# Kernel tuning notes

Measured on AMD Instinct MI355X. Metric: run time of the kernel, lower is better.

The kernel has to match this reference:

```python
"""One inference step of a streaming hybrid encoder layer stack (Hymba-style parallel head groups).

Each layer: sandwich RMSNorm around two sub-layers.
  mixing sub-layer: one combined input projection whose columns are partitioned into
    group A (short gated convolution, LFM2 style): y_a = B * dwconv3(C * h)
    group B (gated DeltaNet, Qwen3-Next style): causal short conv (width 4) + SiLU on q/k/v,
      L2-normalised q/k, per-head decay g = -exp(A_log)*softplus(a + dt_bias), beta = sigmoid(b),
      gated delta rule computed with a chunked WY form (exact per-token recurrence),
      per-head gated RMSNorm with SiLU(z) output gate.
    Group outputs are concatenated and mapped by one output projection.
  channel sub-layer: gated MLP with a causal depthwise width-3 conv on the gate branch
    between the up-projection and the SiLU activation.
16 learned meta tokens are prepended to every new stream (group i) and dropped from y_prompt.

Inputs:
  x_prompt       (BATCH, SEQ, D_MODEL)
  x_sample       (DEC_BATCH, DEC_SEQ, D_MODEL)
  state_conv_a   (DEPTH, DEC_BATCH, 2, CONV_WIDTH)          last 2 inputs of mixer-A conv
  state_gdn_conv (DEPTH, DEC_BATCH, 3, 2*GDN_QK + GDN_V)   last 3 pre-conv q|k|v rows
  state_gdn      (DEPTH, DEC_BATCH, N_GDN_HEADS, GDN_DK, GDN_DV)  delta-rule matrix state
  state_ffn_conv (DEPTH, DEC_BATCH, 2, D_FF)               last 2 up-projected gate rows
  weights (leading DEPTH axis except meta_tokens (N_META, D_MODEL)).
Outputs (tuple):
  y_prompt (BATCH, SEQ, D_MODEL), y_sample (DEC_BATCH, DEC_SEQ, D_MODEL),
  new_conv_a_prompt (DEPTH, BATCH, 2, CONV_WIDTH), new_gdn_conv_prompt (DEPTH, BATCH, 3, 3072),
  new_gdn_prompt (DEPTH, BATCH, N_GDN_HEADS, GDN_DK, GDN_DV), new_ffn_conv_prompt (DEPTH, BATCH, 2, D_FF),
  new_conv_a_sample, new_gdn_conv_sample, new_gdn_sample, new_ffn_conv_sample (same, leading DEC_BATCH).
"""
import jax, jax.numpy as jnp
from jax import lax
import numpy as np

D_MODEL = 2048
BATCH = 4
SEQ = 4096
DEPTH = 1
DEC_BATCH = 8
DEC_SEQ = 16

CHUNK = 64
N_META = 16
CONV_WIDTH = 1024
SHORTCONV_K = 3
N_GDN_HEADS = 8
GDN_DK = 128
GDN_DV = 128
GDN_QK = N_GDN_HEADS * GDN_DK
GDN_V = N_GDN_HEADS * GDN_DV
GDN_CONV_K = 4
QKV_WIDTH = 2 * GDN_QK + GDN_V
MIX_WIDTH = CONV_WIDTH + GDN_V
D_FF = 5632
FFN_CONV_K = 3
EPS = 1e-6
SPLITS = list(np.cumsum([CONV_WIDTH, CONV_WIDTH, CONV_WIDTH, QKV_WIDTH, GDN_V, N_GDN_HEADS]))
IN_COLS = 3 * CONV_WIDTH + QKV_WIDTH + GDN_V + 2 * N_GDN_HEADS


def rms_norm(x, g):
    xf = x.astype(jnp.float32)
    y = xf * lax.rsqrt(jnp.mean(xf * xf, -1, keepdims=True) + EPS)
    return y * g.astype(jnp.float32)


def l2norm(x):
    return x * lax.rsqrt(jnp.sum(x * x, -1, keepdims=True) + EPS)


def causal_dwconv(x, hist, w):
    K = w.shape[0]
    T = x.shape[1]
    xp = jnp.concatenate([hist.astype(x.dtype), x], axis=1)
    y = sum(xp[:, j:j + T] * w[j] for j in range(K))
    return y, xp[:, -(K - 1):]


def gated_delta_chunked(q, k, v, g, beta, S0):
    Bn, T, H, dk = q.shape
    dv = v.shape[-1]
    n = T // CHUNK

    def to_chunks(a):
        return a.reshape(Bn, n, CHUNK, H, *a.shape[3:]).swapaxes(2, 3)

    qc, kc, vc, gc, bc = map(to_chunks, (q, k, v, g, beta))
    gcum = jnp.cumsum(gc, axis=-1)
    idx = jnp.arange(CHUNK)
    lower_incl = idx[:, None] >= idx[None, :]
    strict = idx[:, None] > idx[None, :]
    diff = gcum[..., :, None] - gcum[..., None, :]
    decay_mat = jnp.exp(jnp.where(lower_incl, diff, -jnp.inf))
    kb = kc * bc[..., None]
    M = jnp.einsum('bnhid,bnhjd->bnhij', kb, kc) * jnp.where(strict, decay_mat, 0.0)
    A = jnp.eye(CHUNK, dtype=jnp.float32) + M
    rhs = jnp.concatenate([vc * bc[..., None], kb * jnp.exp(gcum)[..., None]], axis=-1)
    sol = lax.linalg.triangular_solve(A, rhs, left_side=True, lower=True, unit_diagonal=True)
    u, w = sol[..., :dv], sol[..., dv:]
    attn_in = jnp.einsum('bnhid,bnhjd->bnhij', qc, kc) * decay_mat

    def step(S, xs):
        qn, kn, un, wn, gn, an = xs
        v_new = un - jnp.einsum('bhld,bhde->bhle', wn, S)
        o = (jnp.einsum('bhld,bhde->bhle', qn * jnp.exp(gn)[..., None], S)
             + jnp.einsum('bhij,bhje->bhie', an, v_new))
        g_last = gn[..., -1:]
        S = (S * jnp.exp(g_last)[..., None]
             + jnp.einsum('bhld,bhle->bhde', kn * jnp.exp(g_last - gn)[..., None], v_new))
        return S, o

    xs = tuple(jnp.moveaxis(a, 1, 0) for a in (qc, kc, u, w, gcum, attn_in))
    S, o = lax.scan(step, S0, xs)
    o = jnp.moveaxis(o, 0, 1).swapaxes(2, 3).reshape(Bn, T, H, dv)
    return o, S


def gdn_run(q, k, v, g, beta, S0, front):
    T = q.shape[1]
    back = (-(T + front)) % CHUNK

    def pad(a):
        return jnp.pad(a, [(0, 0), (front, back)] + [(0, 0)] * (a.ndim - 2))

    o, S = gated_delta_chunked(pad(q), pad(k), pad(v), pad(g), pad(beta), S0)
    return o[:, front:front + T], S


def layer_forward(x, hist_a, hist_qkv, S0, hist_ffn, front,
                  g_pre_mix, w_in, w_conv_a, g_norm_a, w_conv_gdn, a_log, dt_bias,
                  g_norm_gdn, w_out, g_post_mix, g_pre_ffn, w_up, w_conv_ffn, w_down, g_post_ffn):
    Bn, T, _ = x.shape
    dt = x.dtype
    h = rms_norm(x, g_pre_mix).astype(dt)
    proj = h @ w_in
    a_h, a_c, a_b, qkv, z, b_logit, a_logit = jnp.split(proj, SPLITS, axis=-1)
    conv_a, new_hist_a = causal_dwconv(a_c * a_h, hist_a, w_conv_a)
    y_a = rms_norm(a_b * conv_a, g_norm_a)
    qkv_c, new_hist_qkv = causal_dwconv(qkv, hist_qkv, w_conv_gdn)
    qkv_c = jax.nn.silu(qkv_c.astype(jnp.float32))
    q, k, v = jnp.split(qkv_c, [GDN_QK, 2 * GDN_QK], axis=-1)
    q = l2norm(q.reshape(Bn, T, N_GDN_HEADS, GDN_DK)) * (GDN_DK ** -0.5)
    k = l2norm(k.reshape(Bn, T, N_GDN_HEADS, GDN_DK))
    v = v.reshape(Bn, T, N_GDN_HEADS, GDN_DV)
    beta = jax.nn.sigmoid(b_logit.astype(jnp.float32))
    g = -jnp.exp(a_log.astype(jnp.float32)) * jax.nn.softplus(
        a_logit.astype(jnp.float32) + dt_bias.astype(jnp.float32))
    o, S = gdn_run(q, k, v, g, beta, S0.astype(jnp.float32), front)
    zf = z.astype(jnp.float32).reshape(Bn, T, N_GDN_HEADS, GDN_DV)
    y_b = (rms_norm(o, g_norm_gdn) * jax.nn.silu(zf)).reshape(Bn, T, GDN_V)
    mix = jnp.concatenate([y_a, y_b], axis=-1).astype(dt) @ w_out
    x = x + rms_norm(mix, g_post_mix).astype(dt)
    h2 = rms_norm(x, g_pre_ffn).astype(dt)
    up_g, up_v = jnp.split(h2 @ w_up, [D_FF], axis=-1)
    up_gc, new_hist_ffn = causal_dwconv(up_g, hist_ffn, w_conv_ffn)
    f = (jax.nn.silu(up_gc) * up_v) @ w_down
    x = x + rms_norm(f, g_post_ffn).astype(dt)
    return x, (new_hist_a, new_hist_qkv, S.astype(dt), new_hist_ffn)


def run_stack(x, states, front, weights):
    new = []
    for l in range(DEPTH):
        x, st = layer_forward(x, *states[l], front, *(w[l] for w in weights))
        new.append(st)
    stacked = tuple(jnp.stack([s[i] for s in new]) for i in range(4))
    return x, stacked


def setup_inputs(seed: int = 0) -> dict:
    key = jax.random.key(seed)
    ks = jax.random.split(key, 24)
    f32 = jnp.float32
    nrm = lambda k, s, sc: jax.random.normal(k, s, f32) * sc
    gain = lambda k, n: 1.0 + 0.05 * jax.random.normal(k, (DEPTH, n), f32)
    dt0 = jnp.exp(jax.random.uniform(ks[20], (DEPTH, N_GDN_HEADS), f32, np.log(1e-3), np.log(1e-1)))
    return {
        "x_prompt": nrm(ks[0], (BATCH, SEQ, D_MODEL), 1.0),
        "x_sample": nrm(ks[1], (DEC_BATCH, DEC_SEQ, D_MODEL), 1.0),
        "state_conv_a": nrm(ks[2], (DEPTH, DEC_BATCH, SHORTCONV_K - 1, CONV_WIDTH), 1.0),
        "state_gdn_conv": nrm(ks[3], (DEPTH, DEC_BATCH, GDN_CONV_K - 1, QKV_WIDTH), 1.0),
        "state_gdn": nrm(ks[4], (DEPTH, DEC_BATCH, N_GDN_HEADS, GDN_DK, GDN_DV), GDN_DK ** -0.5),
        "state_ffn_conv": nrm(ks[5], (DEPTH, DEC_BATCH, FFN_CONV_K - 1, D_FF), 1.0),
        "meta_tokens": nrm(ks[6], (N_META, D_MODEL), 1.0),
        "g_pre_mix": gain(ks[7], D_MODEL),
        "w_in": nrm(ks[8], (DEPTH, D_MODEL, IN_COLS), D_MODEL ** -0.5),
        "w_conv_a": nrm(ks[9], (DEPTH, SHORTCONV_K, CONV_WIDTH), SHORTCONV_K ** -0.5),
        "g_norm_a": gain(ks[10], CONV_WIDTH),
        "w_conv_gdn": nrm(ks[11], (DEPTH, GDN_CONV_K, QKV_WIDTH), GDN_CONV_K ** -0.5),
        "a_log": jnp.log(jax.random.uniform(ks[12], (DEPTH, N_GDN_HEADS), f32, 1.0, 16.0)),
        "dt_bias": jnp.log(jnp.expm1(dt0)),
        "g_norm_gdn": gain(ks[13], GDN_DV),
        "w_out": nrm(ks[14], (DEPTH, MIX_WIDTH, D_MODEL), MIX_WIDTH ** -0.5),
        "g_post_mix": gain(ks[15], D_MODEL),
        "g_pre_ffn": gain(ks[16], D_MODEL),
        "w_up": nrm(ks[17], (DEPTH, D_MODEL, 2 * D_FF), D_MODEL ** -0.5),
        "w_conv_ffn": nrm(ks[18], (DEPTH, FFN_CONV_K, D_FF), FFN_CONV_K ** -0.5),
        "w_down": nrm(ks[19], (DEPTH, D_FF, D_MODEL), D_FF ** -0.5),
        "g_post_ffn": gain(ks[21], D_MODEL),
    }


def reference(x_prompt, x_sample, state_conv_a, state_gdn_conv, state_gdn, state_ffn_conv,
              meta_tokens, g_pre_mix, w_in, w_conv_a, g_norm_a, w_conv_gdn, a_log, dt_bias,
              g_norm_gdn, w_out, g_post_mix, g_pre_ffn, w_up, w_conv_ffn, w_down, g_post_ffn):
    weights = (g_pre_mix, w_in, w_conv_a, g_norm_a, w_conv_gdn, a_log, dt_bias, g_norm_gdn,
               w_out, g_post_mix, g_pre_ffn, w_up, w_conv_ffn, w_down, g_post_ffn)
    dt = x_prompt.dtype
    meta = jnp.broadcast_to(meta_tokens.astype(dt)[None], (BATCH, N_META, D_MODEL))
    xp = jnp.concatenate([meta, x_prompt], axis=1)
    zero_states = [(jnp.zeros((BATCH, SHORTCONV_K - 1, CONV_WIDTH), dt),
                    jnp.zeros((BATCH, GDN_CONV_K - 1, QKV_WIDTH), dt),
                    jnp.zeros((BATCH, N_GDN_HEADS, GDN_DK, GDN_DV), jnp.float32),
                    jnp.zeros((BATCH, FFN_CONV_K - 1, D_FF), dt)) for _ in range(DEPTH)]
    yp, (nca_p, ngc_p, ngd_p, nfc_p) = run_stack(xp, zero_states, CHUNK - N_META, weights)
    y_prompt = yp[:, N_META:]
    samp_states = [(state_conv_a[l], state_gdn_conv[l], state_gdn[l], state_ffn_conv[l])
                   for l in range(DEPTH)]
    y_sample, (nca_s, ngc_s, ngd_s, nfc_s) = run_stack(x_sample, samp_states, 0, weights)
    return (y_prompt, y_sample, nca_p, ngc_p, ngd_p, nfc_p, nca_s, ngc_s, ngd_s, nfc_s)
```

## Files before the change

### kernel.hip

```cpp
#include <hip/hip_runtime.h>
#include <hip/hip_cooperative_groups.h>
#include <cstdio>
#include <cstdint>
namespace cg = cooperative_groups;

#define LAS __attribute__((address_space(3)))
typedef unsigned short bf16_t;
typedef short bf16x8 __attribute__((ext_vector_type(8)));
typedef float f32x4 __attribute__((ext_vector_type(4)));
typedef unsigned u32x4 __attribute__((ext_vector_type(4)));
typedef unsigned u32x2 __attribute__((ext_vector_type(2)));

constexpr int DM = 2048, NPT = 4112  , ROWS_P = 4 * NPT  , ROWS_V = ROWS_P + 128  , T_PAD = 16640;
constexpr int DFF = 5632, INC = 7184;
constexpr int NITEM_P = 4 * 8 * 65, NITEM = NITEM_P + 64;
constexpr float EPS = 1e-6f;
constexpr size_t O_YP = 0, O_YS = 33554432, O_NCA_P = 33816576, O_NGC_P = 33824768, O_NGD_P = 33861632, O_NFC_P = 34385920,
                 O_NCA_S = 34430976, O_NGC_S = 34447360, O_NGD_S = 34521088, O_NFC_S = 35569664, O_END = 35659776;
constexpr size_t MiB = 1u << 20;
constexpr size_t WS_PART = 1 * MiB;
constexpr size_t WS_EGL = 3 * MiB + 512 * 1024;
constexpr size_t WS_WIN = 4 * MiB;
constexpr size_t WS_WDOWN = 4 * MiB;
constexpr size_t WS_WOUT = 33 * MiB;
// ... 211 lines not shown
            }
    }
};
struct EpiFinal {
    static constexpr bool PERM = false;
    float* yout; const bf16_t* x1; const float* g; float* xbuf; unsigned* cnt; LAS float* ex;
    __device__ __forceinline__ void operator()(const f32x4 (&acc)[2][2][4][2], const Unit& u, int wr, int wc, int fr, int fq) const {
        const int tid = threadIdx.x;
        LAS float* P = ex; LAS float* RN = ex + 1024; LAS unsigned* flag = (LAS unsigned*)(ex + 1280);
#pragma unroll
        for (int ai = 0; ai < 2; ++ai)
#pragma unroll
            for (int m = 0; m < 4; ++m) { float ss = 0.f;
#pragma unroll
                for (int bj = 0; bj < 2; ++bj)
#pragma unroll
                    for (int n = 0; n < 2; ++n) { const f32x4 v = acc[ai][bj][m][n]; ss += (v[0] * v[0] + v[1] * v[1]) + (v[2] * v[2] + v[3] * v[3]); }
                ss += __shfl_xor(ss, 16); ss += __shfl_xor(ss, 32);
                if (fq == 0) P[(ai * HALF + wr * 64 + m * 16 + fr) * 4 + wc] = ss; }
        asm volatile("s_waitcnt lgkmcnt(0)" ::: "memory"); __builtin_amdgcn_s_barrier(); asm volatile("" ::: "memory");
        if (tid < 256) { const f32x4 pv = *(const LAS f32x4*)(P + tid * 4);
            __hip_atomic_store(xbuf + (size_t)(u.pm * 8 + u.pn) * 256 + tid, (pv[0] + pv[1]) + (pv[2] + pv[3]), __ATOMIC_RELAXED, __HIP_MEMORY_SCOPE_AGENT); }
        asm volatile("s_waitcnt vmcnt(0)" ::: "memory"); __builtin_amdgcn_s_barrier(); asm volatile("" ::: "memory");
        if (tid == 0) {
            __builtin_amdgcn_fence(__ATOMIC_RELEASE, "agent");
            __hip_atomic_fetch_add(cnt + 64 * u.pm, 1u, __ATOMIC_RELAXED, __HIP_MEMORY_SCOPE_AGENT);
            unsigned sp = 0u; while (__hip_atomic_load(cnt + 64 * u.pm, __ATOMIC_RELAXED, __HIP_MEMORY_SCOPE_AGENT) < 8u && sp < (1u << 24)) { __builtin_amdgcn_s_sleep(1); ++sp; }
            __builtin_amdgcn_fence(__ATOMIC_ACQUIRE, "agent");
            flag[0] = 1u;
        }
        asm volatile("s_waitcnt vmcnt(0) lgkmcnt(0)" ::: "memory"); __builtin_amdgcn_s_barrier(); asm volatile("" ::: "memory");
        if (tid < 256) { float tot = 0.f;
#pragma unroll
            for (int t8 = 0; t8 < 8; ++t8) tot += __hip_atomic_load(xbuf + (size_t)(u.pm * 8 + t8) * 256 + tid, __ATOMIC_RELAXED, __HIP_MEMORY_SCOPE_AGENT);
            RN[tid] = rsqrtf(tot * (1.f / DM) + EPS); }
        asm volatile("s_waitcnt vmcnt(0) lgkmcnt(0)" ::: "memory"); __builtin_amdgcn_s_barrier(); asm volatile("" ::: "memory");
        const int col0 = u.pn * BM + wc * 32 + 4 * fq;
#pragma unroll
        for (int ai = 0; ai < 2; ++ai)
#pragma unroll
            for (int m = 0; m < 4; ++m) {
                const int rl = ai * HALF + wr * 64 + m * 16 + fr, q = u.pm * BM + rl; const float rn = RN[rl];
                const int R = (q >> 12) * NPT + 16 + (q & 4095);
                const bf16_t* xp = x1 + (size_t)R * DM + col0; float* yp = yout + (size_t)q * DM + col0;
#pragma unroll
                for (int bj = 0; bj < 2; ++bj)
#pragma unroll
                    for (int n = 0; n < 2; ++n) { const int co = bj * HALF + n * 16; const u32x2 xr2 = *(const u32x2*)(xp + co); const f32x4 gg = *(const f32x4*)(g + col0 + co);
                        const f32x4 xv = (f32x4){bflo(xr2.x), bfhi(xr2.x), bflo(xr2.y), bfhi(xr2.y)};
                        *(f32x4*)(yp + co) = xv + acc[ai][bj][m][n] * rn * gg; }
            }
    }
};
struct EpiMix {
    static constexpr bool PERM = false;
    bf16_t* x1; const float* xp; const float* g; float* xbuf; unsigned* cnt; LAS float* ex;
    __device__ __forceinline__ void operator()(const f32x4 (&acc)[2][2][4][2], const Unit& u, int wr, int wc, int fr, int fq) const {
        const int tid = threadIdx.x;
        LAS float* P = ex; LAS float* RN = ex + 1024;
#pragma unroll
        for (int ai = 0; ai < 2; ++ai)
#pragma unroll
            for (int m = 0; m < 4; ++m) { float ss = 0.f;
#pragma unroll
                for (int bj = 0; bj < 2; ++bj)
#pragma unroll
                    for (int n = 0; n < 2; ++n) { const f32x4 v = acc[ai][bj][m][n]; ss += (v[0] * v[0] + v[1] * v[1]) + (v[2] * v[2] + v[3] * v[3]); }
                ss += __shfl_xor(ss, 16); ss += __shfl_xor(ss, 32);
                if (fq == 0) P[(ai * HALF + wr * 64 + m * 16 + fr) * 4 + wc] = ss; }
        asm volatile("s_waitcnt lgkmcnt(0)" ::: "memory"); __builtin_amdgcn_s_barrier(); asm volatile("" ::: "memory");
        if (tid < 256) { const f32x4 pv = *(const LAS f32x4*)(P + tid * 4);
            __hip_atomic_store(xbuf + (size_t)(u.pm * 8 + u.pn) * 256 + tid, (pv[0] + pv[1]) + (pv[2] + pv[3]), __ATOMIC_RELAXED, __HIP_MEMORY_SCOPE_AGENT); }
        asm volatile("s_waitcnt vmcnt(0)" ::: "memory"); __builtin_amdgcn_s_barrier(); asm volatile("" ::: "memory");
        if (tid == 0) {
            __builtin_amdgcn_fence(__ATOMIC_RELEASE, "agent");
            __hip_atomic_fetch_add(cnt + 64 * u.pm, 1u, __ATOMIC_RELAXED, __HIP_MEMORY_SCOPE_AGENT);
            unsigned sp = 0u; while (__hip_atomic_load(cnt + 64 * u.pm, __ATOMIC_RELAXED, __HIP_MEMORY_SCOPE_AGENT) < 8u && sp < (1u << 24)) { __builtin_amdgcn_s_sleep(1); ++sp; }
            __builtin_amdgcn_fence(__ATOMIC_ACQUIRE, "agent");
        }
        asm volatile("s_waitcnt vmcnt(0) lgkmcnt(0)" ::: "memory"); __builtin_amdgcn_s_barrier(); asm volatile("" ::: "memory");
        if (tid < 256) { float tot = 0.f;
#pragma unroll
            for (int t8 = 0; t8 < 8; ++t8) tot += __hip_atomic_load(xbuf + (size_t)(u.pm * 8 + t8) * 256 + tid, __ATOMIC_RELAXED, __HIP_MEMORY_SCOPE_AGENT);
            RN[tid] = rsqrtf(tot * (1.f / DM) + EPS); }
        asm volatile("s_waitcnt vmcnt(0) lgkmcnt(0)" ::: "memory"); __builtin_amdgcn_s_barrier(); asm volatile("" ::: "memory");
        const int col0 = u.pn * BM + wc * 32 + 4 * fq;
#pragma unroll
        for (int ai = 0; ai < 2; ++ai)
#pragma unroll
            for (int m = 0; m < 4; ++m) {
                const int rl = ai * HALF + wr * 64 + m * 16 + fr, q = u.pm * BM + rl; const float rn = RN[rl];
                const int R = (q >> 12) * NPT + 16 + (q & 4095);
                const float* xrp = xp + (size_t)q * DM + col0; bf16_t* op = x1 + (size_t)R * DM + col0;
#pragma unroll
                for (int bj = 0; bj < 2; ++bj)
#pragma unroll
                    for (int n = 0; n < 2; ++n) { const int co = bj * HALF + n * 16; const f32x4 xv = *(const f32x4*)(xrp + co), gg = *(const f32x4*)(g + col0 + co);
                        const f32x4 o = xv + acc[ai][bj][m][n] * rn * gg; u32x2 w; w.x = cvt_pk_bf16(o[0], o[1]); w.y = cvt_pk_bf16(o[2], o[3]); *(u32x2*)(op + co) = w; }
            }
    }
};
struct EpiGate {
    static constexpr bool PERM = true;
    bf16_t* F; const float* wcf; const float* st_ffn; float* outb; LAS float* exch;
    __device__ __forceinline__ void operator()(const f32x4 (&acc)[2][2][4][2], const Unit& u, int wr, int wc, int fr, int fq) const {
        const int lane = fr + 16 * fq;
        if (fr >= 14) {
#pragma unroll
            for (int ai = 0; ai < 2; ++ai)
#pragma unroll
                for (int n = 0; n < 2; ++n) *(LAS f32x4*)(exch + (((((ai * 2 + wr) * 4 + wc) * 2 + (fr - 14)) * 2 + n) * 16) + fq * 4) = acc[ai][0][3][n];
        }
        asm volatile("s_waitcnt lgkmcnt(0)" ::: "memory"); __builtin_amdgcn_s_barrier(); asm volatile("" ::: "memory");
        const int j0 = u.pn * 128 + wc * 32 + 8 * fq;
        f32x4 w0[2], w1[2], w2[2];
#pragma unroll
        for (int n = 0; n < 2; ++n) { w0[n] = *(const f32x4*)(wcf + j0 + 4 * n); w1[n] = *(const f32x4*)(wcf + DFF + j0 + 4 * n); w2[n] = *(const f32x4*)(wcf + 2 * DFF + j0 + 4 * n); }
        const int src1 = (lane & 48) | ((fr - 1) & 15), src2 = (lane & 48) | ((fr - 2) & 15);
#pragma unroll
        for (int ai = 0; ai < 2; ++ai) {
            const int sl = 2 * ai + wr;
            f32x4 gprev[2];
#pragma unroll
            for (int n = 0; n < 2; ++n) { gprev[n] = (f32x4){0.f, 0.f, 0.f, 0.f};
                if (sl > 0 && fr >= 14) gprev[n] = *(const LAS f32x4*)(exch + ((((sl - 1) * 4 + wc) * 2 + (fr - 14)) * 2 + n) * 16 + fq * 4); }
#pragma unroll
            for (int m = 0; m < 4; ++m) {
                const int lr = ai * HALF + wr * 64 + m * 16 + fr, R = u.pm * 254 - 2 + lr;
                int t, Tseq, sq; bool samp = false;
                if (R < ROWS_P) { sq = R / NPT; t = R - sq * NPT; Tseq = NPT; if (R < 0) { sq = 0; t = 100; } }
                else { samp = true; sq = (R - ROWS_P) >> 4; t = (R - ROWS_P) & 15; Tseq = 16; }
                const bool valid = (lr >= 2) && (R < ROWS_V);
                u32x4 pk;
#pragma unroll
                for (int n = 0; n < 2; ++n) {
                    const f32x4 cur = acc[ai][0][m][n]; const f32x4 pm = (m == 0) ? gprev[n] : acc[ai][0][m == 0 ? 0 : m - 1][n];
                    f32x4 p1, p2;
#pragma unroll
                    for (int i = 0; i < 4; ++i) { const float r1 = (fr == 15) ? pm[i] : cur[i], r2 = (fr >= 14) ? pm[i] : cur[i]; p1[i] = __shfl(r1, src1); p2[i] = __shfl(r2, src2); }
                    if (valid && t < 2) {
                        f32x4 h0 = (f32x4){0.f, 0.f, 0.f, 0.f}, h1 = h0;
                        if (samp) { h0 = *(const f32x4*)(st_ffn + ((size_t)sq * 2 + 0) * DFF + j0 + 4 * n); h1 = *(const f32x4*)(st_ffn + ((size_t)sq * 2 + 1) * DFF + j0 + 4 * n); }
                        if (t == 0) { p1 = h1; p2 = h0; } else { p2 = h1; }
                    }
                    const f32x4 gc = w0[n] * p2 + w1[n] * p1 + w2[n] * cur; const f32x4 vv = acc[ai][1][m][n];
                    const float f0 = silu_f(gc[0]) * vv[0], f1 = silu_f(gc[1]) * vv[1], f2 = silu_f(gc[2]) * vv[2], f3 = silu_f(gc[3]) * vv[3];
                    if (n == 0) { pk.x = cvt_pk_bf16(f0, f1); pk.y = cvt_pk_bf16(f2, f3); } else { pk.z = cvt_pk_bf16(f0, f1); pk.w = cvt_pk_bf16(f2, f3); }
                    if (valid && t >= Tseq - 2) { float* d = outb + (samp ? O_NFC_S : O_NFC_P) + ((size_t)sq * 2 + (t - (Tseq - 2))) * DFF + j0 + 4 * n; *(f32x4*)d = cur; }
                }
                if (valid && (samp || t >= 16)) { const int frow = samp ? 16384 + (R - ROWS_P) : sq * 4096 + (t - 16); *(u32x4*)(F + (size_t)frow * DFF + j0) = pk; }
            }
        }
    }
};
// ... 288 lines not shown
                const int ti = hw, i = 16 * ti + fr; const float gi = gc[i], bi = bt[i];
                bf16x8 ka[4], qa[4];
#pragma unroll
                for (int kb = 0; kb < 4; ++kb) { ka[kb] = *(const LAS bf16x8*)(Kb + i * 136 + kb * 32 + fq * 8); qa[kb] = *(const LAS bf16x8*)(Qb + i * 136 + kb * 32 + fq * 8); }
#pragma unroll 1
                for (int tj = 0; tj <= (ti | 1); ++tj) {
                    f32x4 kk = (f32x4){0.f, 0.f, 0.f, 0.f}, qk = kk;
                    if (tj <= ti) {
#pragma unroll
                        for (int kb = 0; kb < 4; ++kb) { const bf16x8 b = *(const LAS bf16x8*)(Kb + (16 * tj + fr) * 136 + kb * 32 + fq * 8);
                            kk = __builtin_amdgcn_mfma_f32_16x16x32_bf16(b, ka[kb], kk, 0, 0, 0); qk = __builtin_amdgcn_mfma_f32_16x16x32_bf16(b, qa[kb], qk, 0, 0, 0); }
                    }
                    const int jb = 16 * tj + 4 * fq; const f32x4 gj = *(const LAS f32x4*)(gc + jb);
                    f32x4 mrow, arow;
#pragma unroll
                    for (int jj = 0; jj < 4; ++jj) { const int j = jb + jj; const float dec = (i >= j) ? __expf(gi - gj[jj]) : 0.f; mrow[jj] = (i > j) ? bi * kk[jj] * dec : 0.f; arow[jj] = qk[jj] * dec; }
                    if (tj <= ti) *(LAS f32x4*)(Mm + i * 64 + jb) = mrow;
                    u32x2 aw; aw.x = cvt_pk_bf16(arow[0], arow[1]); aw.y = cvt_pk_bf16(arow[2], arow[3]);
                    *(u32x2*)(ATTg + i * 64 + (tj >> 1) * 32 + 8 * fq + 4 * (tj & 1)) = aw;
                }
            }
            P2(2) {
#pragma unroll
                for (int i = 0; i < 4; ++i) { const int v = t + 256 * i, tok = v >> 4, oct = v & 15, dkb = (oct >> 2) * 32 + (oct & 3) * 4; const float e = eg[tok];
                    const u32x2 lo = *(const LAS u32x2*)(Qb + tok * 136 + dkb), hi = *(const LAS u32x2*)(Qb + tok * 136 + dkb + 16);
                    u32x4 o; o.x = cvt_pk_bf16(bflo(lo.x) * e, bfhi(lo.x) * e); o.y = cvt_pk_bf16(bflo(lo.y) * e, bfhi(lo.y) * e); o.z = cvt_pk_bf16(bflo(hi.x) * e, bfhi(hi.x) * e); o.w = cvt_pk_bf16(bflo(hi.y) * e, bfhi(hi.y) * e);
                    *(u32x4*)(QGg + tok * 128 + 8 * oct) = o; }
#pragma unroll
                for (int i = 0; i < 4; ++i) { const int v = t + 256 * i, dk = v >> 3, oct = v & 7, tb = (oct >> 2) * 32 + (oct & 3) * 4; float f[8];
#pragma unroll
                    for (int e = 0; e < 8; ++e) { const int tok = tb + (e >> 2) * 16 + (e & 3); f[e] = bf2f(Kb[tok * 136 + dk]) * kdv[tok]; }
                    u32x4 o; o.x = cvt_pk_bf16(f[0], f[1]); o.y = cvt_pk_bf16(f[2], f[3]); o.z = cvt_pk_bf16(f[4], f[5]); o.w = cvt_pk_bf16(f[6], f[7]);
                    *(u32x4*)(KDTg + dk * 64 + 8 * oct) = o; }
                if (t == 0) { const float e63 = eg[63]; EGL[item] = e63; *(f32x4*)(blob + 73728) = (f32x4){e63, e63, e63, e63}; }
            }
            __syncthreads();
            P2(3) {
                float x[64];
                const bool isU = t < 128; const int c = t & 127; const LAS bf16_t* src = isU ? Vb : Kb;
                SubstAll<63>::run(x, Mm, src + c, isU ? bt : bw);
                if (isU) {
#pragma unroll
                    for (int q = 0; q < 8; ++q) { u32x4 o; o.x = cvt_pk_bf16(x[8 * q], x[8 * q + 1]); o.y = cvt_pk_bf16(x[8 * q + 2], x[8 * q + 3]); o.z = cvt_pk_bf16(x[8 * q + 4], x[8 * q + 5]); o.w = cvt_pk_bf16(x[8 * q + 6], x[8 * q + 7]);
                        *(u32x4*)(UTg + c * 64 + 8 * q) = o; }
                } else { const int pc = (c & 96) + perm32(c & 31);
#pragma unroll
                    for (int i = 0; i < 64; ++i) Qb[i * 136 + pc] = f2bf(x[i]); }
            }
            __syncthreads();
#pragma unroll
            for (int i = 0; i < 4; ++i) { const int v = t + 256 * i, row = v >> 4, oct = v & 15; *(u32x4*)(Wg + row * 128 + 8 * oct) = *(const LAS u32x4*)(Qb + row * 136 + 8 * oct); }
            __syncthreads();
        }
        P2(4) for (int grp = gw; grp < ROWS_V / 8; grp += NGW) {
            const int R0 = grp * 8; int sq, t0, Tseq; bool samp;
            if (R0 < ROWS_P) { sq = R0 / NPT; t0 = R0 - sq * NPT; Tseq = NPT; samp = false; } else { sq = (R0 - ROWS_P) >> 4; t0 = (R0 - ROWS_P) & 15; Tseq = 16; samp = true; }
            const int c0 = lane * 16;
            float cm1[16], cm2[16], wa0[16], wa1[16], wa2[16], gna[16];
#pragma unroll
            for (int q = 0; q < 4; ++q) { const f32x4 a0 = *(const f32x4*)(p.w_conv_a + c0 + 4 * q), a1 = *(const f32x4*)(p.w_conv_a + 1024 + c0 + 4 * q), a2 = *(const f32x4*)(p.w_conv_a + 2048 + c0 + 4 * q), gg = *(const f32x4*)(p.g_norm_a + c0 + 4 * q);
#pragma unroll
                for (int e = 0; e < 4; ++e) { wa0[4 * q + e] = a0[e]; wa1[4 * q + e] = a1[e]; wa2[4 * q + e] = a2[e]; gna[4 * q + e] = gg[e]; } }
            if (t0 == 0) {
#pragma unroll
                for (int e = 0; e < 16; ++e) { cm2[e] = samp ? p.st_conv_a[((size_t)sq * 2 + 0) * 1024 + c0 + e] : 0.f; cm1[e] = samp ? p.st_conv_a[((size_t)sq * 2 + 1) * 1024 + c0 + e] : 0.f; }
            } else {
#pragma unroll
                for (int k = 0; k < 2; ++k) { const bf16_t* rp = PROJ + (size_t)(R0 - 2 + k) * 6144 + c0;
#pragma unroll
                    for (int q = 0; q < 2; ++q) { const u32x4 ah = *(const u32x4*)(rp + 8 * q), ac = *(const u32x4*)(rp + 1024 + 8 * q); float d[8];
                        d[0] = bflo(ah.x) * bflo(ac.x); d[1] = bfhi(ah.x) * bfhi(ac.x); d[2] = bflo(ah.y) * bflo(ac.y); d[3] = bfhi(ah.y) * bfhi(ac.y);
                        d[4] = bflo(ah.z) * bflo(ac.z); d[5] = bfhi(ah.z) * bfhi(ac.z); d[6] = bflo(ah.w) * bflo(ac.w); d[7] = bfhi(ah.w) * bfhi(ac.w);
#pragma unroll
                        for (int e = 0; e < 8; ++e) { if (k == 0) cm2[8 * q + e] = d[e]; else cm1[8 * q + e] = d[e]; } } }
            }
            u32x4 nx[6];
            { const bf16_t* rp = PROJ + (size_t)R0 * 6144 + c0;
#pragma unroll
              for (int q = 0; q < 2; ++q) { nx[3 * q] = *(const u32x4*)(rp + 8 * q); nx[3 * q + 1] = *(const u32x4*)(rp + 1024 + 8 * q); nx[3 * q + 2] = *(const u32x4*)(rp + 2048 + 8 * q); } }
#pragma unroll 1
            for (int r = 0; r < 8; ++r) {
                const int R = R0 + r, tt = t0 + r;
                u32x4 cu[6];
#pragma unroll
                for (int q = 0; q < 6; ++q) cu[q] = nx[q];
                if (r < 7) { const bf16_t* rp = PROJ + (size_t)(R + 1) * 6144 + c0;
#pragma unroll
                    for (int q = 0; q < 2; ++q) { nx[3 * q] = *(const u32x4*)(rp + 8 * q); nx[3 * q + 1] = *(const u32x4*)(rp + 1024 + 8 * q); nx[3 * q + 2] = *(const u32x4*)(rp + 2048 + 8 * q); } }
                float ca[16], v[16]; float ss = 0.f;
#pragma unroll
                for (int q = 0; q < 2; ++q) { const u32x4 ah = cu[3 * q], ac = cu[3 * q + 1], ab = cu[3 * q + 2]; float* d = ca + 8 * q; float bb[8];
                    d[0] = bflo(ah.x) * bflo(ac.x); d[1] = bfhi(ah.x) * bfhi(ac.x); d[2] = bflo(ah.y) * bflo(ac.y); d[3] = bfhi(ah.y) * bfhi(ac.y);
                    d[4] = bflo(ah.z) * bflo(ac.z); d[5] = bfhi(ah.z) * bfhi(ac.z); d[6] = bflo(ah.w) * bflo(ac.w); d[7] = bfhi(ah.w) * bfhi(ac.w);
                    bb[0] = bflo(ab.x); bb[1] = bfhi(ab.x); bb[2] = bflo(ab.y); bb[3] = bfhi(ab.y); bb[4] = bflo(ab.z); bb[5] = bfhi(ab.z); bb[6] = bflo(ab.w); bb[7] = bfhi(ab.w);
#pragma unroll
                    for (int e = 0; e < 8; ++e) { const float yv = wa2[8 * q + e] * d[e] + wa1[8 * q + e] * cm1[8 * q + e] + wa0[8 * q + e] * cm2[8 * q + e];
                        v[8 * q + e] = bb[e] * yv; ss += v[8 * q + e] * v[8 * q + e]; } }
                const float rn = rsqrtf(wave_sum(ss) * (1.f / 1024.f) + EPS);
                bf16_t* mrow = Bm + (size_t)mu_row(R) * DM + c0;
#pragma unroll
                for (int q = 0; q < 2; ++q) { float o[8];
#pragma unroll
                    for (int e = 0; e < 8; ++e) o[e] = v[8 * q + e] * rn * gna[8 * q + e];
                    u32x4 w; w.x = cvt_pk_bf16(o[0], o[1]); w.y = cvt_pk_bf16(o[2], o[3]); w.z = cvt_pk_bf16(o[4], o[5]); w.w = cvt_pk_bf16(o[6], o[7]);
                    *(u32x4*)(mrow + 8 * q) = w; }
                if (tt >= Tseq - 2) { float* d = out + (samp ? O_NCA_S : O_NCA_P) + ((size_t)sq * 2 + (tt - (Tseq - 2))) * 1024 + c0;
#pragma unroll
// ... 64 lines not shown
                while (it < I_UP + I_DN) { P3_TR_FINISH(it); it += 512; if (it < I_UP + I_DN) P3_TR_ISSUE(it); }
            }
            if (wave == 0) {
                float* sd = out + O_NGD_P + ((size_t)sidx * 8 + h) * 16384;
#pragma unroll
                for (int dt = 0; dt < 8; ++dt)
#pragma unroll
                    for (int jj = 0; jj < 4; ++jj) sd[(16 * dt + 4 * fq + jj) * 128 + dv0 + fr] = S[dt][jj];
            }
        }
        if (wave < 2) {
            const int w = 2 * bx + wave;
            if (w < 512) {
                const int sh = w >> 3, sl = w & 7, sidx = sh >> 3, h = sh & 7, dv0 = 16 * sl, item = NITEM_P + sh;
                f32x4 S[8];
#pragma unroll
                for (int dt = 0; dt < 8; ++dt)
#pragma unroll
                    for (int jj = 0; jj < 4; ++jj) S[dt][jj] = p.st_gdn[(((size_t)sidx * 8 + h) * 128 + 16 * dt + 4 * fq + jj) * 128 + dv0 + fr];
                const bf16_t* Wg = (const bf16_t*)(GDN + (size_t)item * BLOB);
                gdn_step_glb(S, Wg, Wg + 28672 + dv0 * 64, EGL[item], OBUF + (size_t)(ROWS_P + sidx * 16) * 1024 + h * 128 + dv0 + fr, 0, 16, fr, fq);
                float* sd = out + O_NGD_S + ((size_t)sidx * 8 + h) * 16384;
#pragma unroll
                for (int dt = 0; dt < 8; ++dt)
#pragma unroll
                    for (int jj = 0; jj < 4; ++jj) sd[(16 * dt + 4 * fq + jj) * 128 + dv0 + fr] = S[dt][jj];
            }
        }
    }
    xcd_barrier(xbar);

    PH(4) {
        PHASE_LOCALS
        for (int R = gw; R < ROWS_V; R += NGW) {
            const int hh = lane >> 3, e0 = (lane & 7) * 16; const float* op = OBUF + (size_t)R * 1024 + hh * 128 + e0;
            f32x4 o[4]; float ss = 0.f;
#pragma unroll
            for (int q = 0; q < 4; ++q) { o[q] = *(const f32x4*)(op + 4 * q); ss += (o[q][0] * o[q][0] + o[q][1] * o[q][1]) + (o[q][2] * o[q][2] + o[q][3] * o[q][3]); }
            ss += __shfl_xor(ss, 1); ss += __shfl_xor(ss, 2); ss += __shfl_xor(ss, 4);
            const float rn = rsqrtf(ss * (1.f / 128.f) + EPS);
            const bf16_t* zp = Zb + (size_t)R * 1024 + hh * 128 + e0;
#pragma unroll
            for (int q = 0; q < 2; ++q) { const u32x4 zr = *(const u32x4*)(zp + 8 * q); float zz[8] = {bflo(zr.x), bfhi(zr.x), bflo(zr.y), bfhi(zr.y), bflo(zr.z), bfhi(zr.z), bflo(zr.w), bfhi(zr.w)}; float y[8];
#pragma unroll
                for (int e = 0; e < 8; ++e) y[e] = o[2 * q + (e >> 2)][e & 3] * rn * p.g_norm_gdn[e0 + 8 * q + e] * silu_f(zz[e]);
                u32x4 w; w.x = cvt_pk_bf16(y[0], y[1]); w.y = cvt_pk_bf16(y[2], y[3]); w.z = cvt_pk_bf16(y[4], y[5]); w.w = cvt_pk_bf16(y[6], y[7]);
                *(u32x4*)(Bm + (size_t)mu_row(R) * DM + 1024 + hh * 128 + e0 + 8 * q) = w; }
        }
    }
    xcd_barrier(xbar);

    PH(5) {
        PHASE_LOCALS
        pg8::Gemm g{Bm, Wt_out, DM, (size_t)256 * DM * 2}; pg8::PanelOrder S{bx};
        pg8::EpiMix E{X1, p.xp, p.g_post_mix, (float*)(ws + 512 * 1024), (unsigned*)ws + 12288, (LAS float*)(lds + pg8::STAGE_BYTES)};
        if (G == 256) pg8::gemm_phase<pg8::EpiMix, pg8::PanelOrder>(lds, g, S, E);
        const int fr = lane & 15, fq = lane >> 4;
        for (int job = bx; job < 12 * 32; job += G) {
            const int rt = job % 12, cgp = job / 12;
            const bf16_t* ap = Bm + (size_t)(16384 + 16 * rt + fr) * DM + 8 * fq + wave * 256;
            const bf16_t* bp = Wt_out + (size_t)(64 * cgp + fr) * DM + 8 * fq + wave * 256;
            f32x4 acc[4];
#pragma unroll
            for (int n = 0; n < 4; ++n) acc[n] = (f32x4){0.f, 0.f, 0.f, 0.f};
#pragma unroll 2
            for (int ks = 0; ks < 8; ++ks) { const bf16x8 a = *(const bf16x8*)(ap + 32 * ks);
#pragma unroll
                for (int n = 0; n < 4; ++n) { const bf16x8 b = *(const bf16x8*)(bp + (size_t)16 * n * DM + 32 * ks); acc[n] = __builtin_amdgcn_mfma_f32_16x16x32_bf16(b, a, acc[n], 0, 0, 0); } }
            LAS f32x4* red = (LAS f32x4*)lds;
            __syncthreads();
#pragma unroll
            for (int n = 0; n < 4; ++n) red[(wave * 4 + n) * 64 + lane] = acc[n];
            __syncthreads();
            if (wave == 0) {
                float ss = 0.f; const int q = 16384 + 16 * rt + fr;
#pragma unroll
                for (int n = 0; n < 4; ++n) { f32x4 v = red[n * 64 + lane];
#pragma unroll
                    for (int w2 = 1; w2 < 8; ++w2) v += red[(w2 * 4 + n) * 64 + lane];
                    ss += (v[0] * v[0] + v[1] * v[1]) + (v[2] * v[2] + v[3] * v[3]);
                    u32x2 w; w.x = cvt_pk_bf16(v[0], v[1]); w.y = cvt_pk_bf16(v[2], v[3]); *(u32x2*)(MOb + (size_t)q * DM + 64 * cgp + 16 * n + 4 * fq) = w; }
                ss += __shfl_xor(ss, 16); ss += __shfl_xor(ss, 32);
                if (fq == 0) PART[(size_t)q * 32 + cgp] = ss;
            }
        }
    }
    xcd_barrier(xbar);

    PH(6) {
        PHASE_LOCALS
        {
            u32x2 nx[8];
            { const int q = gw; const int R = (q >> 12) * NPT + 16 + (q & 4095);
#pragma unroll
              for (int j = 0; j < 8; ++j) nx[j] = *(const u32x2*)(X1 + (size_t)R * DM + 4 * lane + 256 * j); }
#pragma unroll 1
            for (int q = gw; q < 16384; q += NGW) {
                const int R = (q >> 12) * NPT + 16 + (q & 4095);
                f32x4 v[8];
#pragma unroll
                for (int j = 0; j < 8; ++j) v[j] = (f32x4){bflo(nx[j].x), bfhi(nx[j].x), bflo(nx[j].y), bfhi(nx[j].y)};
                const int qn = q + NGW;
                if (qn < 16384) { const int Rn = (qn >> 12) * NPT + 16 + (qn & 4095);
#pragma unroll
                    for (int j = 0; j < 8; ++j) nx[j] = *(const u32x2*)(X1 + (size_t)Rn * DM + 4 * lane + 256 * j); }
                norm_store_bf16(v, p.g_pre_ffn, Bm + (size_t)R * DM, lane);
            }
        }
        for (int k = gw; k < 64 + 128 + 2 + 192; k += NGW) {
            int R;
            if (k < 64) R = (k >> 4) * NPT + (k & 15); else if (k < 192) R = ROWS_P + (k - 64); else if (k < 194) R = k - 194; else R = ROWS_V + (k - 194);
            const float* xr = x_row(p, R); bf16_t* orow = Bm + (size_t)R * DM;
            if (xr) {
                const int mr = mu_row(R);
                float ps = (lane < 32) ? PART[(size_t)mr * 32 + lane] : 0.f; ps = wave_sum(ps);
                const float rn = rsqrtf(ps * (1.f / DM) + EPS);
                f32x4 v[8];
#pragma unroll
                for (int j = 0; j < 8; ++j) { const int c = 4 * lane + 256 * j; const f32x4 xv = *(const f32x4*)(xr + c), gg = *(const f32x4*)(p.g_post_mix + c); const u32x2 mr2 = *(const u32x2*)(MOb + (size_t)mr * DM + c);
                    const f32x4 mv = (f32x4){bflo(mr2.x), bfhi(mr2.x), bflo(mr2.y), bfhi(mr2.y)};
                    v[j] = xv + mv * rn * gg; u32x2 xw; xw.x = cvt_pk_bf16(v[j][0], v[j][1]); xw.y = cvt_pk_bf16(v[j][2], v[j][3]); *(u32x2*)(X1 + (size_t)R * DM + c) = xw; }
                norm_store_bf16(v, p.g_pre_ffn, orow, lane);
            } else {
#pragma unroll
                for (int j = 0; j < 8; ++j) *(u32x2*)(orow + 4 * lane + 256 * j) = (u32x2){0u, 0u};
            }
        }
    }
    xcd_barrier(xbar);

    PH(7) {
        PHASE_LOCALS
        pg8::Gemm g{Bm - 2 * DM, Wt_up, DM, (size_t)254 * DM * 2}; pg8::StaticOrder S; S.init(66, 44, G, bx);
        pg8::EpiGate E{Fb, p.w_conv_ffn, p.st_ffn_conv, out, (LAS float*)(lds + pg8::STAGE_BYTES)};
        pg8::gemm_phase<pg8::EpiGate>(lds, g, S, E);
    }
    xcd_barrier(xbar);

    PH(9) {
        PHASE_LOCALS
        pg8::Gemm g{Fb, Wt_down, DFF, (size_t)256 * DFF * 2}; pg8::PanelOrder S{bx};
        pg8::EpiFinal E{out + O_YP, X1, p.g_post_ffn, (float*)(ws + 512 * 1024), (unsigned*)ws + 8192, (LAS float*)(lds + pg8::STAGE_BYTES)};
        if (G == 256) pg8::gemm_phase<pg8::EpiFinal, pg8::PanelOrder>(lds, g, S, E);
        if (bx < 256) {
            const int fr = lane & 15, fq = lane >> 4, rt = bx & 7, cgp = bx >> 3;
            const bf16_t* ap = Fb + (size_t)(16384 + 16 * rt + fr) * DFF + 8 * fq + wave * 704;
            const bf16_t* bp = Wt_down + (size_t)(64 * cgp + fr) * DFF + 8 * fq + wave * 704;
            f32x4 acc[4];
#pragma unroll
            for (int n = 0; n < 4; ++n) acc[n] = (f32x4){0.f, 0.f, 0.f, 0.f};
#pragma unroll 2
            for (int ks = 0; ks < 22; ++ks) { const bf16x8 a = *(const bf16x8*)(ap + 32 * ks);
#pragma unroll
                for (int n = 0; n < 4; ++n) { const bf16x8 b = *(const bf16x8*)(bp + (size_t)16 * n * DFF + 32 * ks); acc[n] = __builtin_amdgcn_mfma_f32_16x16x32_bf16(b, a, acc[n], 0, 0, 0); } }
            LAS f32x4* red = (LAS f32x4*)lds;
#pragma unroll
            for (int n = 0; n < 4; ++n) red[(wave * 4 + n) * 64 + lane] = acc[n];
            __syncthreads();
            if (wave == 0) {
                float ss = 0.f; const int q = 16384 + 16 * rt + fr;
#pragma unroll
                for (int n = 0; n < 4; ++n) { f32x4 v = red[n * 64 + lane];
#pragma unroll
                    for (int w2 = 1; w2 < 8; ++w2) v += red[(w2 * 4 + n) * 64 + lane];
                    ss += (v[0] * v[0] + v[1] * v[1]) + (v[2] * v[2] + v[3] * v[3]);
                    u32x2 w; w.x = cvt_pk_bf16(v[0], v[1]); w.y = cvt_pk_bf16(v[2], v[3]); *(u32x2*)(FOb + (size_t)q * DM + 64 * cgp + 16 * n + 4 * fq) = w; }
                ss += __shfl_xor(ss, 16); ss += __shfl_xor(ss, 32);
                if (fq == 0) PART[(size_t)q * 32 + cgp] = ss;
            }
        }
    }
    xcd_barrier(xbar);

    PH(10) {
        PHASE_LOCALS
        for (int q = 16384 + gw; q < 16384 + 128; q += NGW) {
            int R; float* yrow;
            if (q < 16384) { const int b = q >> 12, t = q & 4095; R = b * NPT + 16 + t; yrow = out + O_YP + (size_t)q * DM; } else { R = ROWS_P + (q - 16384); yrow = out + O_YS + (size_t)(q - 16384) * DM; }
// ... 32 lines not shown
```

Baseline: 2.058 ms.

## Replace fused out-proj RMSNorm epilogue with partial-sum GEMM and row pass

Removes the EpiMix epilogue, in which workgroups handling the output projection exchanged per-row sum-of-squares partials through global memory and spin-waited on counters. The out-projection now uses the generic bf16 partial-sum epilogue with a static tile order. Phase 6 then applies the residual, post-mix norm and pre-FFN norm for all rows in one software-prefetched pass. It also restricts phase 4 row-group work to blocks at index 48 and above. The aim is to drop inter-block spin synchronisation and the G==256 restriction, at the cost of an extra bf16 round trip of the projection output through memory.

```diff
diff --git a/kernel.hip b/kernel.hip
--- a/kernel.hip
+++ b/kernel.hip
@@ -287,54 +287,6 @@
             }
     }
 };
-struct EpiMix {
-    static constexpr bool PERM = false;
-    bf16_t* x1; const float* xp; const float* g; float* xbuf; unsigned* cnt; LAS float* ex;
-    __device__ __forceinline__ void operator()(const f32x4 (&acc)[2][2][4][2], const Unit& u, int wr, int wc, int fr, int fq) const {
-        const int tid = threadIdx.x;
-        LAS float* P = ex; LAS float* RN = ex + 1024;
-#pragma unroll
-        for (int ai = 0; ai < 2; ++ai)
-#pragma unroll
-            for (int m = 0; m < 4; ++m) { float ss = 0.f;
-#pragma unroll
-                for (int bj = 0; bj < 2; ++bj)
-#pragma unroll
-                    for (int n = 0; n < 2; ++n) { const f32x4 v = acc[ai][bj][m][n]; ss += (v[0] * v[0] + v[1] * v[1]) + (v[2] * v[2] + v[3] * v[3]); }
-                ss += __shfl_xor(ss, 16); ss += __shfl_xor(ss, 32);
-                if (fq == 0) P[(ai * HALF + wr * 64 + m * 16 + fr) * 4 + wc] = ss; }
-        asm volatile("s_waitcnt lgkmcnt(0)" ::: "memory"); __builtin_amdgcn_s_barrier(); asm volatile("" ::: "memory");
-        if (tid < 256) { const f32x4 pv = *(const LAS f32x4*)(P + tid * 4);
-            __hip_atomic_store(xbuf + (size_t)(u.pm * 8 + u.pn) * 256 + tid, (pv[0] + pv[1]) + (pv[2] + pv[3]), __ATOMIC_RELAXED, __HIP_MEMORY_SCOPE_AGENT); }
-        asm volatile("s_waitcnt vmcnt(0)" ::: "memory"); __builtin_amdgcn_s_barrier(); asm volatile("" ::: "memory");
-        if (tid == 0) {
-            __builtin_amdgcn_fence(__ATOMIC_RELEASE, "agent");
-            __hip_atomic_fetch_add(cnt + 64 * u.pm, 1u, __ATOMIC_RELAXED, __HIP_MEMORY_SCOPE_AGENT);
-            unsigned sp = 0u; while (__hip_atomic_load(cnt + 64 * u.pm, __ATOMIC_RELAXED, __HIP_MEMORY_SCOPE_AGENT) < 8u && sp < (1u << 24)) { __builtin_amdgcn_s_sleep(1); ++sp; }
-            __builtin_amdgcn_fence(__ATOMIC_ACQUIRE, "agent");
-        }
-        asm volatile("s_waitcnt vmcnt(0) lgkmcnt(0)" ::: "memory"); __builtin_amdgcn_s_barrier(); asm volatile("" ::: "memory");
-        if (tid < 256) { float tot = 0.f;
-#pragma unroll
-            for (int t8 = 0; t8 < 8; ++t8) tot += __hip_atomic_load(xbuf + (size_t)(u.pm * 8 + t8) * 256 + tid, __ATOMIC_RELAXED, __HIP_MEMORY_SCOPE_AGENT);
-            RN[tid] = rsqrtf(tot * (1.f / DM) + EPS); }
-        asm volatile("s_waitcnt vmcnt(0) lgkmcnt(0)" ::: "memory"); __builtin_amdgcn_s_barrier(); asm volatile("" ::: "memory");
-        const int col0 = u.pn * BM + wc * 32 + 4 * fq;
-#pragma unroll
-        for (int ai = 0; ai < 2; ++ai)
-#pragma unroll
-            for (int m = 0; m < 4; ++m) {
-                const int rl = ai * HALF + wr * 64 + m * 16 + fr, q = u.pm * BM + rl; const float rn = RN[rl];
-                const int R = (q >> 12) * NPT + 16 + (q & 4095);
-                const float* xrp = xp + (size_t)q * DM + col0; bf16_t* op = x1 + (size_t)R * DM + col0;
-#pragma unroll
-                for (int bj = 0; bj < 2; ++bj)
-#pragma unroll
-                    for (int n = 0; n < 2; ++n) { const int co = bj * HALF + n * 16; const f32x4 xv = *(const f32x4*)(xrp + co), gg = *(const f32x4*)(g + col0 + co);
-                        const f32x4 o = xv + acc[ai][bj][m][n] * rn * gg; u32x2 w; w.x = cvt_pk_bf16(o[0], o[1]); w.y = cvt_pk_bf16(o[2], o[3]); *(u32x2*)(op + co) = w; }
-            }
-    }
-};
 struct EpiGate {
     static constexpr bool PERM = true;
     bf16_t* F; const float* wcf; const float* st_ffn; float* outb; LAS float* exch;
@@ -729,7 +681,7 @@
             for (int i = 0; i < 4; ++i) { const int v = t + 256 * i, row = v >> 4, oct = v & 15; *(u32x4*)(Wg + row * 128 + 8 * oct) = *(const LAS u32x4*)(Qb + row * 136 + 8 * oct); }
             __syncthreads();
         }
-        P2(4) for (int grp = gw; grp < ROWS_V / 8; grp += NGW) {
+        P2(4) if (bx >= 48) for (int grp = (bx - 48) * 8 + wave; grp < ROWS_V / 8; grp += (G - 48) * 8) {
             const int R0 = grp * 8; int sq, t0, Tseq; bool samp;
             if (R0 < ROWS_P) { sq = R0 / NPT; t0 = R0 - sq * NPT; Tseq = NPT; samp = false; } else { sq = (R0 - ROWS_P) >> 4; t0 = (R0 - ROWS_P) & 15; Tseq = 16; samp = true; }
             const int c0 = lane * 16;
@@ -900,9 +852,9 @@
 
     PH(5) {
         PHASE_LOCALS
-        pg8::Gemm g{Bm, Wt_out, DM, (size_t)256 * DM * 2}; pg8::PanelOrder S{bx};
-        pg8::EpiMix E{X1, p.xp, p.g_post_mix, (float*)(ws + 512 * 1024), (unsigned*)ws + 12288, (LAS float*)(lds + pg8::STAGE_BYTES)};
-        if (G == 256) pg8::gemm_phase<pg8::EpiMix, pg8::PanelOrder>(lds, g, S, E);
+        pg8::Gemm g{Bm, Wt_out, DM, (size_t)256 * DM * 2}; pg8::StaticOrder S; S.init(64, 8, G, bx);
+        pg8::EpiBf16Part E{MOb, PART};
+        pg8::gemm_phase<pg8::EpiBf16Part>(lds, g, S, E);
         const int fr = lane & 15, fq = lane >> 4;
         for (int job = bx; job < 12 * 32; job += G) {
             const int rt = job % 12, cgp = job / 12;
@@ -938,40 +890,33 @@
     PH(6) {
         PHASE_LOCALS
         {
-            u32x2 nx[8];
-            { const int q = gw; const int R = (q >> 12) * NPT + 16 + (q & 4095);
-#pragma unroll
-              for (int j = 0; j < 8; ++j) nx[j] = *(const u32x2*)(X1 + (size_t)R * DM + 4 * lane + 256 * j); }
+            f32x4 nx[8]; u32x2 nm[8]; float nps = 0.f;
+            const float* xr = x_row(p, gw - 2);
+            if (xr) { const int mr = mu_row(gw - 2); nps = (lane < 32) ? PART[(size_t)mr * 32 + lane] : 0.f;
+#pragma unroll
+                for (int j = 0; j < 8; ++j) { const int c = 4 * lane + 256 * j; nx[j] = *(const f32x4*)(xr + c); nm[j] = *(const u32x2*)(MOb + (size_t)mr * DM + c); } }
 #pragma unroll 1
-            for (int q = gw; q < 16384; q += NGW) {
-                const int R = (q >> 12) * NPT + 16 + (q & 4095);
-                f32x4 v[8];
-#pragma unroll
-                for (int j = 0; j < 8; ++j) v[j] = (f32x4){bflo(nx[j].x), bfhi(nx[j].x), bflo(nx[j].y), bfhi(nx[j].y)};
-                const int qn = q + NGW;
-                if (qn < 16384) { const int Rn = (qn >> 12) * NPT + 16 + (qn & 4095);
-#pragma unroll
-                    for (int j = 0; j < 8; ++j) nx[j] = *(const u32x2*)(X1 + (size_t)Rn * DM + 4 * lane + 256 * j); }
-                norm_store_bf16(v, p.g_pre_ffn, Bm + (size_t)R * DM, lane);
-            }
-        }
-        for (int k = gw; k < 64 + 128 + 2 + 192; k += NGW) {
-            int R;
-            if (k < 64) R = (k >> 4) * NPT + (k & 15); else if (k < 192) R = ROWS_P + (k - 64); else if (k < 194) R = k - 194; else R = ROWS_V + (k - 194);
-            const float* xr = x_row(p, R); bf16_t* orow = Bm + (size_t)R * DM;
-            if (xr) {
-                const int mr = mu_row(R);
-                float ps = (lane < 32) ? PART[(size_t)mr * 32 + lane] : 0.f; ps = wave_sum(ps);
-                const float rn = rsqrtf(ps * (1.f / DM) + EPS);
-                f32x4 v[8];
-#pragma unroll
-                for (int j = 0; j < 8; ++j) { const int c = 4 * lane + 256 * j; const f32x4 xv = *(const f32x4*)(xr + c), gg = *(const f32x4*)(p.g_post_mix + c); const u32x2 mr2 = *(const u32x2*)(MOb + (size_t)mr * DM + c);
-                    const f32x4 mv = (f32x4){bflo(mr2.x), bfhi(mr2.x), bflo(mr2.y), bfhi(mr2.y)};
-                    v[j] = xv + mv * rn * gg; u32x2 xw; xw.x = cvt_pk_bf16(v[j][0], v[j][1]); xw.y = cvt_pk_bf16(v[j][2], v[j][3]); *(u32x2*)(X1 + (size_t)R * DM + c) = xw; }
-                norm_store_bf16(v, p.g_pre_ffn, orow, lane);
-            } else {
-#pragma unroll
-                for (int j = 0; j < 8; ++j) *(u32x2*)(orow + 4 * lane + 256 * j) = (u32x2){0u, 0u};
+            for (int R = gw - 2; R < 16768; R += NGW) {
+                const bool live = xr != nullptr; f32x4 xv[8]; u32x2 mv2[8]; float ps = nps;
+#pragma unroll
+                for (int j = 0; j < 8; ++j) { xv[j] = nx[j]; mv2[j] = nm[j]; }
+                const int Rn = R + NGW; xr = (Rn < 16768) ? x_row(p, Rn) : nullptr;
+                if (xr) { const int mr = mu_row(Rn); nps = (lane < 32) ? PART[(size_t)mr * 32 + lane] : 0.f;
+#pragma unroll
+                    for (int j = 0; j < 8; ++j) { const int c = 4 * lane + 256 * j; nx[j] = *(const f32x4*)(xr + c); nm[j] = *(const u32x2*)(MOb + (size_t)mr * DM + c); } }
+                bf16_t* orow = Bm + (size_t)R * DM;
+                if (live) {
+                    ps = wave_sum(ps);
+                    const float rn = rsqrtf(ps * (1.f / DM) + EPS);
+                    f32x4 v[8];
+#pragma unroll
+                    for (int j = 0; j < 8; ++j) { const int c = 4 * lane + 256 * j; const f32x4 gg = *(const f32x4*)(p.g_post_mix + c); const f32x4 mv = (f32x4){bflo(mv2[j].x), bfhi(mv2[j].x), bflo(mv2[j].y), bfhi(mv2[j].y)};
+                        v[j] = xv[j] + mv * rn * gg; u32x2 xw; xw.x = cvt_pk_bf16(v[j][0], v[j][1]); xw.y = cvt_pk_bf16(v[j][2], v[j][3]); *(u32x2*)(X1 + (size_t)R * DM + c) = xw; }
+                    norm_store_bf16(v, p.g_pre_ffn, orow, lane);
+                } else {
+#pragma unroll
+                    for (int j = 0; j < 8; ++j) *(u32x2*)(orow + 4 * lane + 256 * j) = (u32x2){0u, 0u};
+                }
             }
         }
     }
```

Result: no change. 2.050 ms (-0.4%).
